# Kernel tuning notes

Measured on AMD Instinct MI355X. Metric: run time of the kernel, lower is better.

## Reference

```python
"""One inference step of a 2-layer hybrid decoder trunk with parallel head groups.

Each layer: h = RMSNorm(x); one combined input projection h @ w_in whose columns
are partitioned among three parallel branches (all reading the same h):
  A  multi-scale causal pooling mixer (PoolFormer style), width W_A = 256:
     4 channel groups of 64, trailing-window means over 2/4/8/16 positions
     (cumulative-sum form) minus the token, per-group 64x64 linear map,
     per-channel scale, SiLU gate path.
  B  Conformer convolution module, width W_B = 384 (6 heads x 64):
     GLU(pointwise) -> causal depthwise conv width 31 -> LayerNorm over
     channels -> swish, SiLU gate path.
  C  short gated convolution, width W_C = 384 (6 heads x 64):
     B * conv3(C * x_in), SiLU gate path.
Branch outputs are concatenated (1024) -> one output projection -> residual add.
Then per-layer embedding: x += (p[i] @ w_ple[i]) * sigmoid(x @ w_ple_gate[i]).
Final RMSNorm.

Inputs:
  x_prompt (BATCH, SEQ, D_MODEL), x_sample (DEC_BATCH, DEC_SEQ, D_MODEL)
  state_pool  (DEPTH, DEC_BATCH, 15, 256)  last 15 pooling-input rows
  state_conv  (DEPTH, DEC_BATCH, 30, 384)  last 30 GLU-output rows (Conformer conv)
  state_sconv (DEPTH, DEC_BATCH, 2, 384)   last 2 gated rows C*x_in (short conv)
  p_prompt (DEPTH, BATCH, SEQ, 256), p_sample (DEPTH, DEC_BATCH, DEC_SEQ, 256)
  weights (leading DEPTH axis for per-layer ones)
Returns tuple:
  (y_prompt (BATCH, SEQ, D_MODEL), y_sample (DEC_BATCH, DEC_SEQ, D_MODEL),
   new_state_pool_prompt  (DEPTH, BATCH, 15, 256),
   new_state_pool_sample  (DEPTH, DEC_BATCH, 15, 256),
   new_state_conv_prompt  (DEPTH, BATCH, 30, 384),
   new_state_conv_sample  (DEPTH, DEC_BATCH, 30, 384),
   new_state_sconv_prompt (DEPTH, BATCH, 2, 384),
   new_state_sconv_sample (DEPTH, DEC_BATCH, 2, 384))
"""
import jax, jax.numpy as jnp
from jax import lax
import numpy as np

D_MODEL = 1024
BATCH = 8
SEQ = 2048
DEPTH = 2
DEC_BATCH = 128
DEC_SEQ = 1
PAST_LEN = 16384

MIX_WIDTH = D_MODEL
W_A = D_MODEL // 4
W_B = 3 * D_MODEL // 8
W_C = MIX_WIDTH - W_A - W_B
POOL_WINDOWS = (2, 4, 8, 16)
N_POOL_GROUPS = 4
POOL_GROUP = W_A // N_POOL_GROUPS
POOL_HIST = max(POOL_WINDOWS) - 1
CONV_B_WIDTH = 31
CONV_C_WIDTH = 3
PLE_DIM = 256
EPS = 1e-6
IN_COLS = 2 * W_A + 3 * W_B + 4 * W_C


def _rmsnorm(x, g):
    xf = x.astype(jnp.float32)
    y = xf * lax.rsqrt(jnp.mean(xf * xf, axis=-1, keepdims=True) + EPS)
    return (y * g.astype(jnp.float32)).astype(x.dtype)


def _layernorm(x, g, b):
    xf = x.astype(jnp.float32)
    mu = jnp.mean(xf, axis=-1, keepdims=True)
    xc = xf - mu
    var = jnp.mean(xc * xc, axis=-1, keepdims=True)
    y = xc * lax.rsqrt(var + EPS) * g.astype(jnp.float32) + b.astype(jnp.float32)
    return y.astype(x.dtype)


def _causal_dwconv(hist, u, w):
    """hist (B, K-1, C), u (B, T, C), w (K, C) -> out (B, T, C), new hist (B, K-1, C)."""
    k, c = w.shape
    z = jnp.concatenate([hist.astype(u.dtype), u], axis=1)
    out = lax.conv_general_dilated(
        z, w.astype(u.dtype)[:, None, :], window_strides=(1,), padding='VALID',
        dimension_numbers=('NWC', 'WIO', 'NWC'), feature_group_count=c)
    return out, z[:, z.shape[1] - (k - 1):]


def _pool_mixer(hist, v, pos0, w_mix, scale):
    """Causal multi-scale pooling: per channel group, trailing-window mean minus token.
    hist (B, 15, W_A), v (B, T, W_A); pos0 = absolute position of v[:, 0]."""
    bsz, t_len, _ = v.shape
    z = jnp.concatenate([hist.astype(v.dtype), v], axis=1)
    zf = z.astype(jnp.float32)
    cs = jnp.concatenate([jnp.zeros((bsz, 1, W_A), jnp.float32),
                          jnp.cumsum(zf, axis=1)], axis=1)
    t = jnp.arange(t_len)
    outs = []
    for g, w in enumerate(POOL_WINDOWS):
        csg = cs[:, :, g * POOL_GROUP:(g + 1) * POOL_GROUP]
        s = csg[:, POOL_HIST + 1:POOL_HIST + 1 + t_len] - csg[:, POOL_HIST + 1 - w:POOL_HIST + 1 - w + t_len]
        cnt = jnp.minimum(w, pos0 + t + 1).astype(jnp.float32)
        outs.append(s / cnt[None, :, None])
    pooled = jnp.concatenate(outs, axis=-1) - v.astype(jnp.float32)
    pooled = pooled.reshape(bsz, t_len, N_POOL_GROUPS, POOL_GROUP)
    mixed = jnp.einsum('btgc,gcd->btgd', pooled, w_mix.astype(jnp.float32))
    mixed = mixed.reshape(bsz, t_len, W_A) * scale.astype(jnp.float32)
    return mixed.astype(v.dtype), z[:, z.shape[1] - POOL_HIST:]


def _layer(x, pe, h_pool, h_conv, h_sconv, pos0, norm_g, w_in, w_pool_mix, pool_scale,
           conv_b_w, conv_b_b, ln_b_g, ln_b_b, sconv_w, w_out, w_ple, w_ple_gate):
    h = _rmsnorm(x, norm_g)
    proj = h @ w_in
    sizes = [W_A, W_A, W_B, W_B, W_B, W_C, W_C, W_C, W_C]
    idx = [int(i) for i in np.cumsum(sizes)[:-1]]
    v_a, z_a, a_b, g_b, z_b, x_c, b_c, c_c, z_c = jnp.split(proj, idx, axis=-1)
    y_a, n_pool = _pool_mixer(h_pool, v_a, pos0, w_pool_mix, pool_scale)
    y_a = y_a * jax.nn.silu(z_a)
    u_b = a_b * jax.nn.sigmoid(g_b)
    c_b, n_conv = _causal_dwconv(h_conv, u_b, conv_b_w)
    c_b = c_b + conv_b_b
    y_b = jax.nn.silu(_layernorm(c_b, ln_b_g, ln_b_b)) * jax.nn.silu(z_b)
    u_c = c_c * x_c
    s_c, n_sconv = _causal_dwconv(h_sconv, u_c, sconv_w)
    y_c = b_c * s_c * jax.nn.silu(z_c)
    y = jnp.concatenate([y_a, y_b, y_c], axis=-1) @ w_out
    x = x + y
    gate = jax.nn.sigmoid((x @ w_ple_gate).astype(jnp.float32)).astype(x.dtype)
    x = x + (pe @ w_ple) * gate
    return x, n_pool, n_conv, n_sconv


def setup_inputs(seed: int = 0) -> dict:
    key = jax.random.key(seed)
    ks = jax.random.split(key, 24)
    f32 = jnp.float32
    nrm = lambda k, s, sc: jax.random.normal(k, s, f32) * sc
    return {
        "x_prompt": nrm(ks[0], (BATCH, SEQ, D_MODEL), 1.0),
        "x_sample": nrm(ks[1], (DEC_BATCH, DEC_SEQ, D_MODEL), 1.0),
        "state_pool": nrm(ks[2], (DEPTH, DEC_BATCH, POOL_HIST, W_A), 1.0),
        "state_conv": nrm(ks[3], (DEPTH, DEC_BATCH, CONV_B_WIDTH - 1, W_B), 0.5),
        "state_sconv": nrm(ks[4], (DEPTH, DEC_BATCH, CONV_C_WIDTH - 1, W_C), 1.0),
        "p_prompt": nrm(ks[5], (DEPTH, BATCH, SEQ, PLE_DIM), 1.0),
        "p_sample": nrm(ks[6], (DEPTH, DEC_BATCH, DEC_SEQ, PLE_DIM), 1.0),
        "norm_g": 1.0 + nrm(ks[7], (DEPTH, D_MODEL), 0.02),
        "w_in": nrm(ks[8], (DEPTH, D_MODEL, IN_COLS), D_MODEL ** -0.5),
        "w_pool_mix": nrm(ks[9], (DEPTH, N_POOL_GROUPS, POOL_GROUP, POOL_GROUP), POOL_GROUP ** -0.5),
        "pool_scale": 1.0 + nrm(ks[10], (DEPTH, W_A), 0.02),
        "conv_b_w": nrm(ks[11], (DEPTH, CONV_B_WIDTH, W_B), CONV_B_WIDTH ** -0.5),
        "conv_b_b": nrm(ks[12], (DEPTH, W_B), 0.02),
        "ln_b_g": 1.0 + nrm(ks[13], (DEPTH, W_B), 0.02),
        "ln_b_b": nrm(ks[14], (DEPTH, W_B), 0.02),
        "sconv_w": nrm(ks[15], (DEPTH, CONV_C_WIDTH, W_C), CONV_C_WIDTH ** -0.5),
        "w_out": nrm(ks[16], (DEPTH, MIX_WIDTH, D_MODEL), MIX_WIDTH ** -0.5),
        "w_ple": nrm(ks[17], (DEPTH, PLE_DIM, D_MODEL), PLE_DIM ** -0.5),
        "w_ple_gate": nrm(ks[18], (DEPTH, D_MODEL, D_MODEL), D_MODEL ** -0.5),
        "final_norm_g": 1.0 + nrm(ks[19], (D_MODEL,), 0.02),
    }


def reference(x_prompt, x_sample, state_pool, state_conv, state_sconv, p_prompt, p_sample,
              norm_g, w_in, w_pool_mix, pool_scale, conv_b_w, conv_b_b, ln_b_g, ln_b_b,
              sconv_w, w_out, w_ple, w_ple_gate, final_norm_g):
    xp, xs = x_prompt, x_sample
    bp = x_prompt.shape[0]
    dt = x_prompt.dtype
    pool_p, pool_s, conv_p, conv_s, sconv_p, sconv_s = [], [], [], [], [], []
    for i in range(DEPTH):
        lw = (norm_g[i], w_in[i], w_pool_mix[i], pool_scale[i], conv_b_w[i], conv_b_b[i],
              ln_b_g[i], ln_b_b[i], sconv_w[i], w_out[i], w_ple[i], w_ple_gate[i])
        xp, a, b, c = _layer(
            xp, p_prompt[i],
            jnp.zeros((bp, POOL_HIST, W_A), dt),
            jnp.zeros((bp, CONV_B_WIDTH - 1, W_B), dt),
            jnp.zeros((bp, CONV_C_WIDTH - 1, W_C), dt),
            0, *lw)
        pool_p.append(a); conv_p.append(b); sconv_p.append(c)
        xs, a, b, c = _layer(xs, p_sample[i], state_pool[i], state_conv[i], state_sconv[i],
                             PAST_LEN, *lw)
        pool_s.append(a); conv_s.append(b); sconv_s.append(c)
    y_prompt = _rmsnorm(xp, final_norm_g)
    y_sample = _rmsnorm(xs, final_norm_g)
    return (y_prompt, y_sample,
            jnp.stack(pool_p), jnp.stack(pool_s),
            jnp.stack(conv_p), jnp.stack(conv_s),
            jnp.stack(sconv_p), jnp.stack(sconv_s))
```

## Files before the change

### kernel.hip

```cpp
#include <hip/hip_runtime.h>
#include <cstdio>
#include <cstdint>

#ifndef MK_N_LAUNCHES
#define MK_N_LAUNCHES 1
#endif

namespace pg8 {
#define PG8_LAS __attribute__((address_space(3)))
typedef unsigned short bf16_t;
typedef short bf16x8 __attribute__((ext_vector_type(8)));
typedef float f32x4 __attribute__((ext_vector_type(4)));
typedef unsigned u32x4 __attribute__((ext_vector_type(4)));
typedef unsigned u32x2 __attribute__((ext_vector_type(2)));
constexpr int BM = 256, BK = 64, HALF = 128, HTB = HALF * BK * 2  , STAGE_BYTES = 8 * HTB, NXCD = 8, WGM = 8;

__host__ __device__ __forceinline__ int lds_byte(int r, int c) { const int st = (r >> 4) * 2 + (c >> 5), rr = r & 15, cc = c & 31, ob = rr * 64 + cc * 2; return st * 1024 + (ob ^ (((ob >> 9) & 1) << 5)); }
__host__ __device__ __forceinline__ void stage_rc(int b, int& R, int& C) { const int st = b / 1024, sb = b % 1024, swz = sb ^ (((sb >> 9) & 1) << 5); R = (st >> 1) * 16 + swz / 64; C = (st & 1) * 32 + (swz % 64) / 2; }
__host__ __device__ __forceinline__ int perm32(int rho) { const int n = rho >> 4, i = rho & 15; return 8 * (i >> 2) + 4 * n + (i & 3); }

struct Unit { int pm, pn; };
struct Gemm { const bf16_t* A; const bf16_t* Bt; int M, N, K; };

struct StaticOrder {
// ... 291 lines not shown
        for (int ai = 0; ai < 2; ++ai)
#pragma unroll
            for (int m = 0; m < 4; ++m) {
                const int row = rowb + ai * 128 + m * 16;
                const f32x4* sp = (const f32x4*)(ssq + (size_t)row * 16);
                const f32x4 s0 = sp[0], s1 = sp[1], s2 = sp[2], s3 = sp[3];
                const float ss = ((s0[0] + s0[1]) + (s0[2] + s0[3])) + ((s1[0] + s1[1]) + (s1[2] + s1[3])) + ((s2[0] + s2[1]) + (s2[2] + s2[3])) + ((s3[0] + s3[1]) + (s3[2] + s3[3]));
                const float rs = __builtin_amdgcn_rsqf(ss * (1.0f / D) + EPS);
                const f32x4 h0a = acc[ai][0][m][0] * rs, h0b = acc[ai][0][m][1] * rs, h1a = acc[ai][1][m][0] * rs, h1b = acc[ai][1][m][1] * rs;
                bf16* trow = T + (size_t)row * TW + cl;
                if (ty == 0 || ty == 1 || ty == 2) {
                    f32x4 oa, ob;
                    if (ty == 0) { oa = h0a * sig4(h1a); ob = h0b * sig4(h1b); }
                    else if (ty == 1) { oa = h0a * h1a; ob = h0b * h1b; }
                    else { oa = h0a * silu4(h1a); ob = h0b * silu4(h1b); }
                    *(v4u*)(trow + oc0) = pack8(oa, ob);
                    if (has_state && ty != 2) {
                        float* p = (ty == 0) ? state_ptr(out, layer, row, 30, 384, O_CONVP, O_CONVS) : state_ptr(out, layer, row, 2, 384, O_SCP, O_SCS);
                        if (p) { *(f32x4*)(p + sc0 + cl) = oa; *(f32x4*)(p + sc0 + cl + 4) = ob; }
                    }
                } else if (ty == 3) {
                    *(v4u*)(trow + oc0) = pack8(h0a, h0b); *(v4u*)(trow + oc1) = pack8(h1a, h1b);
                    if (has_state) { float* p = state_ptr(out, layer, row, 15, 256, O_POOLP, O_POOLS);
                        if (p) { *(f32x4*)(p + cl) = h0a; *(f32x4*)(p + cl + 4) = h0b; *(f32x4*)(p + 128 + cl) = h1a; *(f32x4*)(p + 128 + cl + 4) = h1b; } }
                } else if (ty == 4) {
                    *(v4u*)(trow + oc0) = pack8(silu4(h0a), silu4(h0b)); *(v4u*)(trow + oc1) = pack8(silu4(h1a), silu4(h1b));
                } else {
                    *(v4u*)(trow + oc0) = pack8(silu4(h0a), silu4(h0b));
                }
            }
    }
};

struct EpiOut {
    static constexpr bool PERM = true, AFTER_DRAIN = false;
    const float* xp; const float* xs; float* xres; bf16* xb; int layer;
    __device__ __forceinline__ void operator()(const f32x4 (&acc)[2][2][4][2], const Unit& u, int wr, int wc, int fr, int fq) const {
        const int cl = u.pn * 256 + wc * 32 + 8 * fq, rowb = u.pm * 256 + wr * 64 + fr;
#pragma unroll
        for (int ai = 0; ai < 2; ++ai)
#pragma unroll
            for (int m = 0; m < 4; ++m) {
                const int row = rowb + ai * 128 + m * 16;
                if (row < MROWS) {
                    const float* rin = (layer == 0) ? (row < MP ? xp + (size_t)row * D : xs + (size_t)(row - MP) * D) : xres + (size_t)row * D;
#pragma unroll
                    for (int bj = 0; bj < 2; ++bj) { const int col = cl + bj * 128;
                        const f32x4 a = *(const f32x4*)(rin + col), b = *(const f32x4*)(rin + col + 4);
                        const f32x4 v0 = acc[ai][bj][m][0] + a, v1 = acc[ai][bj][m][1] + b;
                        float* o = xres + (size_t)row * D + col; *(f32x4*)o = v0; *(f32x4*)(o + 4) = v1;
                        *(v4u*)(xb + (size_t)row * D + col) = pack8(v0, v1); }
                }
            }
    }
};

struct EpiPlain {
    static constexpr bool PERM = true, AFTER_DRAIN = false;
    bf16* O;
    __device__ __forceinline__ void operator()(const f32x4 (&acc)[2][2][4][2], const Unit& u, int wr, int wc, int fr, int fq) const {
        const int cl = u.pn * 256 + wc * 32 + 8 * fq, rowb = u.pm * 256 + wr * 64 + fr;
#pragma unroll
        for (int ai = 0; ai < 2; ++ai)
#pragma unroll
            for (int m = 0; m < 4; ++m) { const int row = rowb + ai * 128 + m * 16;
#pragma unroll
                for (int bj = 0; bj < 2; ++bj) *(v4u*)(O + (size_t)row * D + cl + bj * 128) = pack8(acc[ai][bj][m][0], acc[ai][bj][m][1]); }
    }
};

struct EpiGate {
    static constexpr bool PERM = true, AFTER_DRAIN = false;
    float* xres; const bf16* ple; bf16* xb; float* ssq;
    __device__ __forceinline__ void operator()(const f32x4 (&acc)[2][2][4][2], const Unit& u, int wr, int wc, int fr, int fq) const {
        const int cl = u.pn * 256 + wc * 32 + 8 * fq, rowb = u.pm * 256 + wr * 64 + fr;
#pragma unroll
        for (int ai = 0; ai < 2; ++ai)
#pragma unroll
            for (int m = 0; m < 4; ++m) {
                const int row = rowb + ai * 128 + m * 16;
                const bool valid = row < MROWS;
                float ss = 0.f;
#pragma unroll
                for (int bj = 0; bj < 2; ++bj) { const int col = cl + bj * 128;
                    float* o = xres + (size_t)row * D + col;
                    f32x4 a = (f32x4){0.f, 0.f, 0.f, 0.f}, b = a;
                    if (valid) { a = *(const f32x4*)o; b = *(const f32x4*)(o + 4); }
                    const v4u pw = *(const v4u*)(ple + (size_t)row * D + col);
                    const f32x4 pa = (f32x4){bf_lo(pw.x), bf_hi(pw.x), bf_lo(pw.y), bf_hi(pw.y)}, pb = (f32x4){bf_lo(pw.z), bf_hi(pw.z), bf_lo(pw.w), bf_hi(pw.w)};
                    const f32x4 v0 = a + pa * sig4(acc[ai][bj][m][0]), v1 = b + pb * sig4(acc[ai][bj][m][1]);
                    ss += (v0[0] * v0[0] + v0[1] * v0[1]) + (v0[2] * v0[2] + v0[3] * v0[3]) + (v1[0] * v1[0] + v1[1] * v1[1]) + (v1[2] * v1[2] + v1[3] * v1[3]);
                    if (valid) { *(f32x4*)o = v0; *(f32x4*)(o + 4) = v1; *(v4u*)(xb + (size_t)row * D + col) = pack8(v0, v1); }
                }
                ss += __shfl_xor(ss, 16); ss += __shfl_xor(ss, 32);
                if (fq == 0) ssq[(size_t)row * 16 + u.pn * 4 + wc] = ss;
            }
    }
};

__device__ __forceinline__ int in_half_src(int hh) {
    const int t = hh >> 1, h = hh & 1;
    if (t < 3) return (h ? 896 : 512) + 128 * t;
    if (t < 6) return (h ? 1664 : 2432) + 128 * (t - 3);
    if (t < 9) return (h ? 2816 : 2048) + 128 * (t - 6);
    if (t == 9) return h ? 128 : 0;
    if (t == 10) return h ? 384 : 256;
    if (t == 11) return h ? 1408 : 1280;
    return 1536;
}
__device__ __forceinline__ void p0_transpose_item(const float* W, int K, int N, int src_n0, bf16* WT, int dst_row0, const float* gscale, LAS float* scr, int k0, int lane) {
#pragma unroll 8
    for (int i = 0; i < 32; ++i) { const int kk = 2 * i + (lane >> 5); float w = W[(size_t)(k0 + kk) * N + src_n0 + (lane & 31)]; if (gscale) w *= gscale[k0 + kk]; scr[kk * 33 + (lane & 31)] = w; }
    LDS_WAIT(); asm volatile("" ::: "memory");
    const int c = lane & 7;
#pragma unroll
    for (int j = 0; j < 4; ++j) { const int n = (lane >> 3) + 8 * j; const LAS float* s = scr + (8 * c) * 33 + n;
        v4u o; o.x = pk2(s[0 * 33], s[1 * 33]); o.y = pk2(s[2 * 33], s[3 * 33]); o.z = pk2(s[4 * 33], s[5 * 33]); o.w = pk2(s[6 * 33], s[7 * 33]);
        *(GAS v4u*)(WT + (size_t)(dst_row0 + n) * K + k0 + 8 * c) = o; }
    LDS_WAIT(); asm volatile("" ::: "memory");
}
__device__ __forceinline__ void p0_prologue(Frame& F, const Args& A) {
    LAS float* scr = (LAS float*)(F.lds + RING_OFF + F.wave * 16384);
    const int gw = F.vcu * NWAVES + F.wave, NGW = F.G * NWAVES;
    constexpr int I_IN = 16 * 104, I_SQ = 16 * 32, I_PLE = 4 * 32, I_L = I_IN + 2 * I_SQ + I_PLE, NITEMS = 2 * I_L;
    for (int it = gw; it < NITEMS; it += NGW) {
        const int l = it / I_L; int r = it % I_L;
// ... 19 lines not shown
        const int l = it / MROWS, m = it % MROWS;
        const float* prow = m < MP ? A.in[I_PP] + ((size_t)l * MP + m) * PLED : A.in[I_PS] + ((size_t)l * NS + (m - MP)) * PLED;
        const f32x4 v = ((const GAS f32x4*)prow)[F.lane];
        ((GAS v2u*)(ws_bf(F, WS_PE + l * PE_STRIDE) + (size_t)m * PLED))[F.lane] = (v2u){pk2(v.x, v.y), pk2(v.z, v.w)};
    }
    { const int gt0 = F.vcu * (NWAVES * 64) + F.tid, NGT0 = F.G * NWAVES * 64;
      for (int i = gt0; i < 2 * NS * (192 + 128 + 192); i += NGT0) {
          if (i < 2 * NS * 192) { const int ls = i / 192, ch = 2 * (i % 192), l = ls / NS;
              const float* st = A.in[I_SCONV] + (size_t)ls * 30 * WB + ch; const float* cw = A.in[I_CBW] + (size_t)l * 31 * WB + ch;
              f32x2 a = *(const GAS f32x2*)(A.in[I_CBB] + l * WB + ch);
#pragma unroll 10
              for (int k = 0; k < 30; ++k) a += *(const GAS f32x2*)(cw + k * WB) * *(const GAS f32x2*)(st + k * WB);
              *(GAS f32x2*)((float*)(F.ws + WS_PSB) + (size_t)ls * WB + ch) = a; }
          else if (i < 2 * NS * 320) { const int i2 = i - 2 * NS * 192, ls = i2 / 128, cp = i2 % 128, ch = 2 * cp, w = 2 << (cp >> 5);
              const float* st = A.in[I_SPOOL] + (size_t)ls * 15 * WA + ch; f32x2 a = (f32x2){0.f, 0.f};
              for (int j = 1; j < w; ++j) a += *(const GAS f32x2*)(st + (15 - j) * WA);
              *(GAS f32x2*)((float*)(F.ws + WS_PSA) + (size_t)ls * WA + ch) = a; }
          else { const int i2 = i - 2 * NS * 320, ls = i2 / 192, ch = 2 * (i2 % 192), l = ls / NS;
              const float* st = A.in[I_SSCONV] + (size_t)ls * 2 * WC + ch; const float* w = A.in[I_SCW] + (size_t)l * 3 * WC + ch;
              *(GAS f32x2*)((float*)(F.ws + WS_PSC) + (size_t)ls * WC + ch) = *(const GAS f32x2*)w * *(const GAS f32x2*)st + *(const GAS f32x2*)(w + WC) * *(const GAS f32x2*)(st + WC); }
      } }
    const int gt = F.vcu * (NWAVES * 64) + F.tid, NGT = F.G * NWAVES * 64;
    for (int i = gt; i < 2 * NS * 14 * 64; i += NGT) { const int ls = i / (14 * 64), r = i % (14 * 64);
        ((GAS f32x4*)(F.out + O_POOLS + (size_t)ls * 15 * 256))[r] = ((const GAS f32x4*)(A.in[I_SPOOL] + (size_t)ls * 15 * 256 + 256))[r]; }
    for (int i = gt; i < 2 * NS * 29 * 96; i += NGT) { const int ls = i / (29 * 96), r = i % (29 * 96);
        ((GAS f32x4*)(F.out + O_CONVS + (size_t)ls * 30 * 384))[r] = ((const GAS f32x4*)(A.in[I_SCONV] + (size_t)ls * 30 * 384 + 384))[r]; }
    for (int i = gt; i < 2 * NS * 96; i += NGT) { const int ls = i / 96, r = i % 96;
        ((GAS f32x4*)(F.out + O_SCS + (size_t)ls * 2 * 384))[r] = ((const GAS f32x4*)(A.in[I_SSCONV] + (size_t)ls * 2 * 384 + 384))[r]; }
}

__device__ __forceinline__ int opaque0() { int z; asm volatile("s_mov_b32 %0, 0" : "=s"(z)); return z; }
__device__ __forceinline__ f32x2 ldbf2(const bf16* p) { const unsigned u = *(const GAS unsigned*)p; return (f32x2){bf_lo(u), bf_hi(u)}; }
typedef short bf16x8_t __attribute__((ext_vector_type(8)));
constexpr int MX_CWS = 0, MX_UBS = 47616, MX_VAS = 82944, MX_CB = 98816, MX_PLB = 123392, MX_END = 131840, PLB_LD = 264;
constexpr int MX_NCH_UB = 46 * 48, MX_NCH = MX_NCH_UB + 31 * 32;
static_assert(MX_END <= LDSCTL_OFF, "mixer LDS map");
__device__ __forceinline__ void mixer_phase(Frame& F, const Args& A, int layer) {
    LAS float* CWS = (LAS float*)(F.lds + MX_CWS);
    LAS unsigned* UBS = (LAS unsigned*)(F.lds + MX_UBS);
    LAS unsigned* VAS = (LAS unsigned*)(F.lds + MX_VAS);
    LAS float* CB = (LAS float*)(F.lds + MX_CB);
    LAS bf16* PLB = (LAS bf16*)(F.lds + MX_PLB);
    const bf16* T = ws_bf(F, WS_T); bf16* Y = ws_bf(F, WS_Y);
    const int tid = F.tid + opaque0(), lane = tid & 63, wave = F.wave, fr = lane & 15, fq = lane >> 4;
    { const GAS f32x4* cwg = (const GAS f32x4*)(A.in[I_CBW] + (size_t)layer * 31 * WB);
      for (int i = tid; i < 31 * 96; i += 512) ((LAS f32x4*)CWS)[i] = cwg[i]; }
    bf16x8_t wf[2][2];
    { const float* wm = A.in[I_WMIX] + (size_t)layer * 16384 + (size_t)(wave >> 1) * 4096;
#pragma unroll
      for (int a = 0; a < 2; ++a)
#pragma unroll
          for (int ks = 0; ks < 2; ++ks) { const float* p = wm + (32 * ks + 8 * fq) * 64 + 16 * (2 * (wave & 1) + a) + fr;
              v4u w; w.x = pk2(p[0], p[64]); w.y = pk2(p[128], p[192]); w.z = pk2(p[256], p[320]); w.w = pk2(p[384], p[448]); wf[a][ks] = __builtin_bit_cast(bf16x8_t, w); } }
    const float* cbias = A.in[I_CBB] + layer * WB; const float* lg = A.in[I_LNG] + layer * WB; const float* lb = A.in[I_LNB] + layer * WB;
    const float* sw = A.in[I_SCW] + layer * 3 * WC; const float* psc = A.in[I_PSCALE] + layer * WA;
    const float* PSB = (const float*)(F.ws + WS_PSB) + (size_t)layer * NS * WB; const float* PSA = (const float*)(F.ws + WS_PSA) + (size_t)layer * NS * WA; const float* PSC = (const float*)(F.ws + WS_PSC) + (size_t)layer * NS * WC;
    v4u pf[7];
#define MX_PREFETCH(uu) do { const int r0_ = (uu) * 16, t0_ = r0_ & 2047; _Pragma("unroll") for (int i_ = 0; i_ < 7; ++i_) { const int c_ = tid + 512 * i_; v4u v_ = (v4u){0u, 0u, 0u, 0u}; \
        if (c_ < MX_NCH_UB) { const int j_ = c_ / 48, cc_ = c_ % 48; if (t0_ - 30 + j_ >= 0) v_ = *(const GAS v4u*)(T + (size_t)(r0_ - 30 + j_) * TW + T_UB + cc_ * 8); } \
        else if (c_ < MX_NCH) { const int c2_ = c_ - MX_NCH_UB, j_ = c2_ >> 5, cc_ = c2_ & 31; if (t0_ - 15 + j_ >= 0) v_ = *(const GAS v4u*)(T + (size_t)(r0_ - 15 + j_) * TW + T_VA + cc_ * 8); } \
        pf[i_] = v_; } } while (0)
    int u = blockIdx.x;
    if (u < 1024) MX_PREFETCH(u);
    for (; u < 1032; u += gridDim.x) {
        const bool smp = u >= 1024;
        const int row0 = smp ? MP + (u - 1024) * 16 : u * 16;
        const int t0 = smp ? 0 : (row0 & 2047);
        __syncthreads();
        if (!smp) {
#pragma unroll
            for (int i = 0; i < 7; ++i) { const int c = tid + 512 * i;
                if (c < MX_NCH_UB) *(LAS v4u*)(UBS + 4 * c) = pf[i]; else if (c < MX_NCH) *(LAS v4u*)(VAS + 4 * (c - MX_NCH_UB)) = pf[i]; }
        }
        { const int un = u + gridDim.x; if (un < 1024) MX_PREFETCH(un); }
        __syncthreads();
        if (tid < 384) {
            const int tz = tid + opaque0(), cp = tz % 192, tb = tz / 192, ch = 2 * cp;
            if (!smp) {
                const f32x2 bias = *(const GAS f32x2*)(cbias + ch);
                const LAS unsigned* ub = UBS + (8 * tb) * 192 + cp;
                f32x2 in[38];
#pragma unroll
                for (int j = 0; j < 38; ++j) { const unsigned w = ub[j * 192]; in[j] = (f32x2){bf_lo(w), bf_hi(w)}; }
                f32x2 a[8];
#pragma unroll
                for (int i = 0; i < 8; ++i) a[i] = bias;
#pragma unroll
                for (int k = 0; k < 31; ++k) { const f32x2 w = *(const LAS f32x2*)(CWS + k * WB + ch);
#pragma unroll
                    for (int i = 0; i < 8; ++i) a[i] += w * in[i + k]; }
#pragma unroll
                for (int i = 0; i < 8; ++i) *(LAS f32x2*)(CB + (8 * tb + i) * WB + ch) = a[i];
            } else {
                const f32x2 w30 = *(const LAS f32x2*)(CWS + 30 * WB + ch);
#pragma unroll
                for (int i = 0; i < 8; ++i) { const int s = (u - 1024) * 16 + 8 * tb + i;
                    *(LAS f32x2*)(CB + (8 * tb + i) * WB + ch) = *(const GAS f32x2*)(PSB + (size_t)s * WB + ch) + w30 * ldbf2(T + (size_t)(MP + s) * TW + T_UB + ch); }
            }
        }
        { const int lz = lane + opaque0();
#pragma unroll
          for (int q = 0; q < 4; ++q) { const int wt = wave + 8 * q, g = wt & 3, tk = 2 * (wt >> 2) + (lz >> 5), cp = 32 * g + (lz & 31), w = 2 << g;
              f32x2 s, v;
              if (!smp) { const LAS unsigned* vr = VAS + (15 + tk) * 128 + cp; const unsigned x0 = vr[0]; v = (f32x2){bf_lo(x0), bf_hi(x0)}; s = v;
                  for (int j = 1; j < w; ++j) { const unsigned x = vr[-j * 128]; s += (f32x2){bf_lo(x), bf_hi(x)}; }
                  const int t = t0 + tk; s = s * (1.0f / (float)(w < t + 1 ? w : t + 1)); }
              else { const int sq = (u - 1024) * 16 + tk; v = ldbf2(T + (size_t)(MP + sq) * TW + T_VA + 2 * cp); s = (*(const GAS f32x2*)(PSA + (size_t)sq * WA + 2 * cp) + v) * (1.0f / (float)w); }
              s = s - v;
              *(LAS unsigned*)(PLB + tk * PLB_LD + 2 * cp) = pk2(s.x, s.y); } }
        __syncthreads();
        const int tze = tid + opaque0();
        unsigned eu0[6], eu1[6], eu2[6], ebz[6];
#pragma unroll
        for (int q = 0; q < 6; ++q) { const int task = tze + 512 * q, tk = task / 192, cp = task % 192, ch = 2 * cp, row = row0 + tk, t = t0 + tk;
            const bf16* p = T + (size_t)row * TW + T_UC + ch;
            eu0[q] = *(const GAS unsigned*)p; ebz[q] = *(const GAS unsigned*)(p + (T_BZ - T_UC));
            eu1[q] = (!smp && t >= 1) ? *(const GAS unsigned*)(p - TW) : 0u; eu2[q] = (!smp && t >= 2) ? *(const GAS unsigned*)(p - 2 * TW) : 0u; }
        { const int lz = lane + opaque0();
#pragma unroll
          for (int q = 0; q < 2; ++q) { const int tk = 2 * wave + q, row = row0 + tk;
            f32x2 x[3]; float s = 0.f;
#pragma unroll
            for (int j = 0; j < 3; ++j) { x[j] = *(LAS f32x2*)(CB + tk * WB + 128 * j + 2 * lz); s += x[j].x + x[j].y; }
            const float mean = wave_sum(s) * (1.0f / WB); float s2 = 0.f;
#pragma unroll
            for (int j = 0; j < 3; ++j) { x[j] = x[j] - mean; s2 += x[j].x * x[j].x + x[j].y * x[j].y; }
            const float rstd = __builtin_amdgcn_rsqf(wave_sum(s2) * (1.0f / WB) + EPS);
#pragma unroll
            for (int j = 0; j < 3; ++j) { const int ch = 128 * j + 2 * lz;
                const f32x2 g = *(const GAS f32x2*)(lg + ch), b = *(const GAS f32x2*)(lb + ch), z = ldbf2(T + (size_t)row * TW + T_SZB + ch);
                const f32x2 y = x[j] * rstd * g + b;
                *(GAS unsigned*)(Y + (size_t)row * D + WA + ch) = pk2(siluf_(y.x) * z.x, siluf_(y.y) * z.y); }
          } }
        { const int g = wave >> 1;
          const bf16x8_t p0 = *(const LAS bf16x8_t*)(PLB + fr * PLB_LD + 64 * g + 8 * fq), p1 = *(const LAS bf16x8_t*)(PLB + fr * PLB_LD + 64 * g + 32 + 8 * fq);
#pragma unroll
          for (int a = 0; a < 2; ++a) {
              f32x4 acc = (f32x4){0.f, 0.f, 0.f, 0.f};
              acc = __builtin_amdgcn_mfma_f32_16x16x32_bf16(wf[a][0], p0, acc, 0, 0, 0);
              acc = __builtin_amdgcn_mfma_f32_16x16x32_bf16(wf[a][1], p1, acc, 0, 0, 0);
              const int ch = 64 * g + 16 * (2 * (wave & 1) + a) + 4 * fq, row = row0 + fr;
              const f32x4 sc = *(const GAS f32x4*)(psc + ch); const v2u zz = *(const GAS v2u*)(T + (size_t)row * TW + T_SZA + ch);
              *(GAS v2u*)(Y + (size_t)row * D + ch) = (v2u){pk2(acc[0] * sc[0] * bf_lo(zz.x), acc[1] * sc[1] * bf_hi(zz.x)), pk2(acc[2] * sc[2] * bf_lo(zz.y), acc[3] * sc[3] * bf_hi(zz.y))}; } }
#pragma unroll
        for (int q = 0; q < 6; ++q) { const int task = tze + 512 * q, tk = task / 192, cp = task % 192, ch = 2 * cp, row = row0 + tk;
            const f32x2 w2 = *(const GAS f32x2*)(sw + 2 * WC + ch); f32x2 s = w2 * (f32x2){bf_lo(eu0[q]), bf_hi(eu0[q])};
            if (!smp) s += *(const GAS f32x2*)(sw + ch) * (f32x2){bf_lo(eu2[q]), bf_hi(eu2[q])} + *(const GAS f32x2*)(sw + WC + ch) * (f32x2){bf_lo(eu1[q]), bf_hi(eu1[q])};
            else s += *(const GAS f32x2*)(PSC + (size_t)(row - MP) * WC + ch);
            *(GAS unsigned*)(Y + (size_t)row * D + WA + WB + ch) = pk2(s.x * bf_lo(ebz[q]), s.y * bf_hi(ebz[q])); }
    }
#undef MX_PREFETCH
    __syncthreads();
}

template <int MODE, int KSTEPS  >
__device__ __forceinline__ void skinny_task(Frame& F, int task, const bf16* A, const bf16* Bt, int K, const float* xin, float* xres, bf16* ob, const bf16* ple, float* ssq) {
    const int tid = F.tid + opaque0(), lane = tid & 63, wave = F.wave, fr = lane & 15, fq = lane >> 4;
    const int rb = task >> 4, cb = task & 15;
    LAS float* P = (LAS float*)(F.lds + RING_OFF);
    const bf16* ap = A + (size_t)(rb * 16 + fr) * K + wave * (KSTEPS * 32) + 8 * fq;
    const bf16* bp = Bt + (size_t)(cb * 64 + fr) * K + wave * (KSTEPS * 32) + 8 * fq;
    bf16x8_t af[KSTEPS], bfr[4][KSTEPS];
#pragma unroll
    for (int ks = 0; ks < KSTEPS; ++ks) { af[ks] = *(const GAS bf16x8_t*)(ap + 32 * ks);
#pragma unroll
        for (int ct = 0; ct < 4; ++ct) bfr[ct][ks] = *(const GAS bf16x8_t*)(bp + (size_t)(16 * ct) * K + 32 * ks); }
    __syncthreads();
#pragma unroll
    for (int ct = 0; ct < 4; ++ct) { f32x4 acc = (f32x4){0.f, 0.f, 0.f, 0.f};
#pragma unroll
        for (int ks = 0; ks < KSTEPS; ++ks) acc = __builtin_amdgcn_mfma_f32_16x16x32_bf16(bfr[ct][ks], af[ks], acc, 0, 0, 0);
        *(LAS f32x4*)(P + (wave * 16 + fr) * 64 + 16 * ct + 4 * fq) = acc; }
    __syncthreads();
    const int r = tid >> 5, c2 = (tid & 31) * 2;
    f32x2 v = (f32x2){0.f, 0.f};
#pragma unroll
    for (int w = 0; w < 8; ++w) v += *(const LAS f32x2*)(P + (w * 16 + r) * 64 + c2);
    const int row = MP + rb * 16 + r, col = cb * 64 + c2;
    if (MODE == 0) { const f32x2 x = *(const GAS f32x2*)(xin + (size_t)(rb * 16 + r) * D + col); v += x;
        *(GAS f32x2*)(xres + (size_t)row * D + col) = v; *(GAS unsigned*)(ob + (size_t)row * D + col) = pk2(v.x, v.y); }
    else if (MODE == 1) { *(GAS unsigned*)(ob + (size_t)row * D + col) = pk2(v.x, v.y); }
    else { const f32x2 x = *(const GAS f32x2*)(xres + (size_t)row * D + col), p = ldbf2(ple + (size_t)row * D + col);
        v = x + p * (f32x2){sigmoidf_(v.x), sigmoidf_(v.y)};
        *(GAS f32x2*)(xres + (size_t)row * D + col) = v; *(GAS unsigned*)(ob + (size_t)row * D + col) = pk2(v.x, v.y);
        float ss = v.x * v.x + v.y * v.y;
#pragma unroll
        for (int o = 1; o < 32; o <<= 1) ss += __shfl_xor(ss, o);
        if ((tid & 31) == 0) ssq[(size_t)row * 16 + cb] = ss; }
}

__device__ __forceinline__ void final_norm_phase(Frame& F, const Args& A) {
    const int gw = F.vcu * NWAVES + F.wave, NGW = F.G * NWAVES;
    const float* SSQ = (const float*)(F.ws + WS_SSQ);
    f32x4 g[4];
#pragma unroll
    for (int j = 0; j < 4; ++j) g[j] = ((const GAS f32x4*)A.in[I_FNG])[F.lane + 64 * j];
    for (int m = gw; m < MROWS; m += NGW) {
        float s = (F.lane < 16) ? SSQ[(size_t)m * 16 + F.lane] : 0.f;
        s = wave_sum(s);
        const float rs = __builtin_amdgcn_rsqf(s * (1.0f / D) + EPS);
        GAS f32x4* xr = (GAS f32x4*)(F.out + (size_t)m * D) + F.lane;
#pragma unroll
        for (int j = 0; j < 4; ++j) { const f32x4 v = xr[64 * j]; xr[64 * j] = v * rs * g[j]; }
    }
}

__global__ void __launch_bounds__(NWAVES * 64, 2) mk_fwd(Args args) {
    extern __shared__ __attribute__((aligned(16))) unsigned char lds[];
    Frame F;
    F.lds = (LAS unsigned char*)lds;
    F.MISC = (volatile LAS unsigned*)(F.lds + MISC_OFF);
    F.tid = threadIdx.x; F.lane = F.tid & 63; F.wave = __builtin_amdgcn_readfirstlane(F.tid >> 6);
    F.G = gridDim.x; { const int bx = blockIdx.x; F.vcu = (F.G % 8 == 0) ? (bx % 8) * (F.G / 8) + bx / 8 : bx; }
    F.ws = args.ws; F.out = args.out;
    F.ctl = (gu32*)(args.ws + WS_CTL);
    for (int u = F.tid; u < (LDS_BYTES - LDSCTL_OFF) / 4; u += NWAVES * 64) ((LAS unsigned*)(F.lds + LDSCTL_OFF))[u] = 0u;
    __syncthreads();
    XcdBarrier bar; bar.bar = (unsigned*)(F.ctl + CW_BAR); bar.x = 0; bar.st = nullptr;
    if (N_LAUNCHES == 1) bar = xcd_barrier_post((unsigned*)(F.ctl + CW_BAR), F.MISC + 8);
#define GRID_BAR() do { if (N_LAUNCHES == 1) xcd_barrier(bar); } while (0)
    const int lo = args.ph_lo, hi = args.ph_hi;
#define IN(k) (lo <= (k) && (k) < hi)
#define BOTH(k) (IN(k) && IN((k) + 1))
    float* SSQ = (float*)(F.ws + WS_SSQ);
    if (IN(0)) {
#ifndef SKIP_P0
        p0_prologue(F, args);
#endif
        if (BOTH(0)) GRID_BAR(); }
#pragma unroll 1
    for (int l = 0; l < 2; ++l) {
        const int pb = 1 + 4 * l;
        bf16* XBA = ws_bf(F, WS_XBA); bf16* XBB = ws_bf(F, WS_XBB);
        if (IN(pb)) {
            pg8::Gemm g{XBA, ws_bf(F, WS_WIN + l * WIN_STRIDE), MT, NIN, D}; pg8::StaticOrder S; S.init(MT, NIN, F.G, (int)blockIdx.x);
            EpiIn E{ws_bf(F, WS_T), SSQ, F.out, l};
#ifndef SKIP_GIN
            pg8::gemm_phase<EpiIn, pg8::StaticOrder, PG8_ALIGN, PG8_SP2>(F.lds + RING_OFF, g, S, E);
#endif
            if (BOTH(pb)) GRID_BAR();
        }
        if (IN(pb + 1)) {
#ifndef SKIP_MIX
            mixer_phase(F, args, l);
#endif
            if (BOTH(pb + 1)) GRID_BAR(); }
        if (IN(pb + 2)) {
#ifndef SKIP_SKINNY
            for (int task = (int)blockIdx.x; task < 256; task += (int)gridDim.x) {
              if (task < 128) skinny_task<0, 4>(F, task, ws_bf(F, WS_Y) + (size_t)MP * D, ws_bf(F, WS_WOUT + l * W1K_STRIDE), D, l == 0 ? args.in[I_XS] : F.out + (size_t)MP * D, F.out, XBB, nullptr, nullptr);
              else skinny_task<1, 1>(F, task - 128, ws_bf(F, WS_PE + l * PE_STRIDE) + (size_t)MP * PLED, ws_bf(F, WS_WPLE + l * WPLE_STRIDE), PLED, nullptr, nullptr, ws_bf(F, WS_PLEO), nullptr, nullptr);
              __syncthreads(); }
#endif
            { pg8::Gemm g{ws_bf(F, WS_Y), ws_bf(F, WS_WOUT + l * W1K_STRIDE), MP, D, D}; pg8::StaticOrder S; S.init(MP, D, F.G, (int)blockIdx.x);
              EpiOut E{args.in[I_XP], args.in[I_XS], F.out, XBB, l};
#ifndef SKIP_GOUT
              pg8::gemm_phase<EpiOut, pg8::StaticOrder, PG8_ALIGN, PG8_SP2>(F.lds + RING_OFF, g, S, E);
#endif
            }
            { pg8::Gemm g{ws_bf(F, WS_PE + l * PE_STRIDE), ws_bf(F, WS_WPLE + l * WPLE_STRIDE), MP, D, PLED}; pg8::StaticOrder S; S.init(MP, D, F.G, (int)blockIdx.x);
              EpiPlain E{ws_bf(F, WS_PLEO)};
#ifndef SKIP_GPLE
              pg8::gemm_phase<EpiPlain, pg8::StaticOrder, PG8_ALIGN, PG8_SP2>(F.lds + RING_OFF, g, S, E);
#endif
            }
            if (BOTH(pb + 2)) GRID_BAR();
        }
        if (IN(pb + 3)) {
#ifndef SKIP_SKINNY
            for (int task = (int)blockIdx.x; task < 128; task += (int)gridDim.x) {
              skinny_task<2, 4>(F, task, XBB + (size_t)MP * D, ws_bf(F, WS_WG + l * W1K_STRIDE), D, nullptr, F.out, XBA, ws_bf(F, WS_PLEO), SSQ);
              __syncthreads(); }
#endif
            pg8::Gemm g{XBB, ws_bf(F, WS_WG + l * W1K_STRIDE), MP, D, D}; pg8::StaticOrder S; S.init(MP, D, F.G, (int)blockIdx.x);
            EpiGate E{F.out, ws_bf(F, WS_PLEO), XBA, SSQ};
#ifndef SKIP_GGATE
            pg8::gemm_phase<EpiGate, pg8::StaticOrder, PG8_ALIGN, PG8_SP2>(F.lds + RING_OFF, g, S, E);
#endif
            if (BOTH(pb + 3)) GRID_BAR();
        }
    }
#ifndef SKIP_FN
    if (IN(9)) final_norm_phase(F, args);
#endif
#undef IN
#undef BOTH
}

extern "C" void kernel_launch(void* const* d_in, const int* in_sizes, int n_in, void* d_out, int out_size, void* d_ws, size_t ws_size, hipStream_t stream) {
    static int grid = 0;
    if (grid == 0) {
        if (n_in != 20 || out_size != (int)O_END || ws_size < WS_END) { fprintf(stderr, "kernel_launch: unexpected shapes: n_in %d out %d ws %zu\n", n_in, out_size, ws_size); grid = -1; return; }
        int dev = 0, cus = 0, per_cu = 0;
        if (hipGetDevice(&dev) != hipSuccess || hipDeviceGetAttribute(&cus, hipDeviceAttributeMultiprocessorCount, dev) != hipSuccess) { grid = -1; return; }
        if (hipFuncSetAttribute((const void*)mk_fwd, hipFuncAttributeMaxDynamicSharedMemorySize, LDS_BYTES) != hipSuccess) { fprintf(stderr, "kernel_launch: hipFuncSetAttribute failed\n"); grid = -1; return; }
        if (hipOccupancyMaxActiveBlocksPerMultiprocessor(&per_cu, (const void*)mk_fwd, NWAVES * 64, LDS_BYTES) != hipSuccess || per_cu < 1)
            fprintf(stderr, "kernel_launch: occupancy query reports %d workgroups per CU\n", per_cu);
        (void)hipGetLastError();
        grid = cus;
    }
    if (grid < 0) return;
    (void)hipMemsetAsync((char*)d_ws + WS_CTL, 0, CTL_ZERO_BYTES, stream);
    Args a{};
    for (int i = 0; i < 20; ++i) a.in[i] = (const float*)d_in[i];
    a.out = (float*)d_out; a.ws = (unsigned char*)d_ws;
    if (N_LAUNCHES == 1) { a.ph_lo = 0; a.ph_hi = N_PHASES; a.li = 0; hipLaunchKernelGGL(mk_fwd, dim3(grid), dim3(NWAVES * 64), LDS_BYTES, stream, a); }
    else for (int li = 0; li < N_PHASES; ++li) { a.ph_lo = li; a.ph_hi = li + 1; a.li = li; hipLaunchKernelGGL(mk_fwd, dim3(grid), dim3(NWAVES * 64), LDS_BYTES, stream, a); }
}
// ... 1 lines not shown
```

Baseline: 820.9 us.

## Carry residual stream in bf16 only, stage mixer params in LDS, hoist gate loads

Removes the fp32 residual copy: the out-projection and gate epilogues, the skinny decode tasks and the final norm now read and write the residual as bf16 in the workspace buffers, instead of keeping both an fp32 and a bf16 copy. The intent is to roughly halve epilogue memory traffic. The mixer also stages its per-layer bias, LayerNorm, short-conv and pool-scale parameters in LDS and issues the gate (z) loads early so they overlap the prefetch. The trade-off is lower precision, since rounding to bf16 now accumulates across layers, and the row-validity guards are dropped.

```diff
diff --git a/kernel.hip b/kernel.hip
--- a/kernel.hip
+++ b/kernel.hip
@@ -347,25 +347,20 @@
     }
 };
 
+__device__ __forceinline__ void unpack8(const v4u w, f32x4& a, f32x4& b) { a = (f32x4){bf_lo(w.x), bf_hi(w.x), bf_lo(w.y), bf_hi(w.y)}; b = (f32x4){bf_lo(w.z), bf_hi(w.z), bf_lo(w.w), bf_hi(w.w)}; }
 struct EpiOut {
     static constexpr bool PERM = true, AFTER_DRAIN = false;
-    const float* xp; const float* xs; float* xres; bf16* xb; int layer;
+    const bf16* xin; bf16* xout;
     __device__ __forceinline__ void operator()(const f32x4 (&acc)[2][2][4][2], const Unit& u, int wr, int wc, int fr, int fq) const {
         const int cl = u.pn * 256 + wc * 32 + 8 * fq, rowb = u.pm * 256 + wr * 64 + fr;
 #pragma unroll
         for (int ai = 0; ai < 2; ++ai)
 #pragma unroll
             for (int m = 0; m < 4; ++m) {
-                const int row = rowb + ai * 128 + m * 16;
-                if (row < MROWS) {
-                    const float* rin = (layer == 0) ? (row < MP ? xp + (size_t)row * D : xs + (size_t)(row - MP) * D) : xres + (size_t)row * D;
-#pragma unroll
-                    for (int bj = 0; bj < 2; ++bj) { const int col = cl + bj * 128;
-                        const f32x4 a = *(const f32x4*)(rin + col), b = *(const f32x4*)(rin + col + 4);
-                        const f32x4 v0 = acc[ai][bj][m][0] + a, v1 = acc[ai][bj][m][1] + b;
-                        float* o = xres + (size_t)row * D + col; *(f32x4*)o = v0; *(f32x4*)(o + 4) = v1;
-                        *(v4u*)(xb + (size_t)row * D + col) = pack8(v0, v1); }
-                }
+                const size_t ro = (size_t)(rowb + ai * 128 + m * 16) * D + cl;
+#pragma unroll
+                for (int bj = 0; bj < 2; ++bj) { f32x4 a, b; unpack8(*(const v4u*)(xin + ro + bj * 128), a, b);
+                    *(v4u*)(xout + ro + bj * 128) = pack8(acc[ai][bj][m][0] + a, acc[ai][bj][m][1] + b); }
             }
     }
 };
@@ -386,27 +381,20 @@
 
 struct EpiGate {
     static constexpr bool PERM = true, AFTER_DRAIN = false;
-    float* xres; const bf16* ple; bf16* xb; float* ssq;
+    const bf16* xin; const bf16* ple; bf16* xout; float* ssq;
     __device__ __forceinline__ void operator()(const f32x4 (&acc)[2][2][4][2], const Unit& u, int wr, int wc, int fr, int fq) const {
         const int cl = u.pn * 256 + wc * 32 + 8 * fq, rowb = u.pm * 256 + wr * 64 + fr;
 #pragma unroll
         for (int ai = 0; ai < 2; ++ai)
 #pragma unroll
             for (int m = 0; m < 4; ++m) {
-                const int row = rowb + ai * 128 + m * 16;
-                const bool valid = row < MROWS;
+                const int row = rowb + ai * 128 + m * 16; const size_t ro = (size_t)row * D + cl;
                 float ss = 0.f;
 #pragma unroll
-                for (int bj = 0; bj < 2; ++bj) { const int col = cl + bj * 128;
-                    float* o = xres + (size_t)row * D + col;
-                    f32x4 a = (f32x4){0.f, 0.f, 0.f, 0.f}, b = a;
-                    if (valid) { a = *(const f32x4*)o; b = *(const f32x4*)(o + 4); }
-                    const v4u pw = *(const v4u*)(ple + (size_t)row * D + col);
-                    const f32x4 pa = (f32x4){bf_lo(pw.x), bf_hi(pw.x), bf_lo(pw.y), bf_hi(pw.y)}, pb = (f32x4){bf_lo(pw.z), bf_hi(pw.z), bf_lo(pw.w), bf_hi(pw.w)};
+                for (int bj = 0; bj < 2; ++bj) { f32x4 a, b, pa, pb; unpack8(*(const v4u*)(xin + ro + bj * 128), a, b); unpack8(*(const v4u*)(ple + ro + bj * 128), pa, pb);
                     const f32x4 v0 = a + pa * sig4(acc[ai][bj][m][0]), v1 = b + pb * sig4(acc[ai][bj][m][1]);
                     ss += (v0[0] * v0[0] + v0[1] * v0[1]) + (v0[2] * v0[2] + v0[3] * v0[3]) + (v1[0] * v1[0] + v1[1] * v1[1]) + (v1[2] * v1[2] + v1[3] * v1[3]);
-                    if (valid) { *(f32x4*)o = v0; *(f32x4*)(o + 4) = v1; *(v4u*)(xb + (size_t)row * D + col) = pack8(v0, v1); }
-                }
+                    *(v4u*)(xout + ro + bj * 128) = pack8(v0, v1); }
                 ss += __shfl_xor(ss, 16); ss += __shfl_xor(ss, 32);
                 if (fq == 0) ssq[(size_t)row * 16 + u.pn * 4 + wc] = ss;
             }
@@ -492,7 +480,7 @@
 __device__ __forceinline__ int opaque0() { int z; asm volatile("s_mov_b32 %0, 0" : "=s"(z)); return z; }
 __device__ __forceinline__ f32x2 ldbf2(const bf16* p) { const unsigned u = *(const GAS unsigned*)p; return (f32x2){bf_lo(u), bf_hi(u)}; }
 typedef short bf16x8_t __attribute__((ext_vector_type(8)));
-constexpr int MX_CWS = 0, MX_UBS = 47616, MX_VAS = 82944, MX_CB = 98816, MX_PLB = 123392, MX_END = 131840, PLB_LD = 264;
+constexpr int MX_CWS = 0, MX_UBS = 47616, MX_VAS = 82944, MX_CB = 98816, MX_PLB = 123392, MX_PRM = 131840, MX_END = MX_PRM + 2560 * 4, PLB_LD = 264;
 constexpr int MX_NCH_UB = 46 * 48, MX_NCH = MX_NCH_UB + 31 * 32;
 static_assert(MX_END <= LDSCTL_OFF, "mixer LDS map");
 __device__ __forceinline__ void mixer_phase(Frame& F, const Args& A, int layer) {
@@ -501,10 +489,15 @@
     LAS unsigned* VAS = (LAS unsigned*)(F.lds + MX_VAS);
     LAS float* CB = (LAS float*)(F.lds + MX_CB);
     LAS bf16* PLB = (LAS bf16*)(F.lds + MX_PLB);
+    LAS float* PRM = (LAS float*)(F.lds + MX_PRM);
+    LAS float* cbias = PRM; LAS float* lg = PRM + 384; LAS float* lb = PRM + 768; LAS float* sw = PRM + 1152; LAS float* psc = PRM + 2304;
     const bf16* T = ws_bf(F, WS_T); bf16* Y = ws_bf(F, WS_Y);
     const int tid = F.tid + opaque0(), lane = tid & 63, wave = F.wave, fr = lane & 15, fq = lane >> 4;
     { const GAS f32x4* cwg = (const GAS f32x4*)(A.in[I_CBW] + (size_t)layer * 31 * WB);
-      for (int i = tid; i < 31 * 96; i += 512) ((LAS f32x4*)CWS)[i] = cwg[i]; }
+      for (int i = tid; i < 31 * 96; i += 512) ((LAS f32x4*)CWS)[i] = cwg[i];
+      if (tid < 384) { cbias[tid] = A.in[I_CBB][layer * WB + tid]; lg[tid] = A.in[I_LNG][layer * WB + tid]; lb[tid] = A.in[I_LNB][layer * WB + tid]; }
+      for (int i = tid; i < 3 * 384; i += 512) sw[i] = A.in[I_SCW][layer * 3 * WC + i];
+      if (tid < 256) psc[tid] = A.in[I_PSCALE][layer * WA + tid]; }
     bf16x8_t wf[2][2];
     { const float* wm = A.in[I_WMIX] + (size_t)layer * 16384 + (size_t)(wave >> 1) * 4096;
 #pragma unroll
@@ -512,8 +505,6 @@
 #pragma unroll
           for (int ks = 0; ks < 2; ++ks) { const float* p = wm + (32 * ks + 8 * fq) * 64 + 16 * (2 * (wave & 1) + a) + fr;
               v4u w; w.x = pk2(p[0], p[64]); w.y = pk2(p[128], p[192]); w.z = pk2(p[256], p[320]); w.w = pk2(p[384], p[448]); wf[a][ks] = __builtin_bit_cast(bf16x8_t, w); } }
-    const float* cbias = A.in[I_CBB] + layer * WB; const float* lg = A.in[I_LNG] + layer * WB; const float* lb = A.in[I_LNB] + layer * WB;
-    const float* sw = A.in[I_SCW] + layer * 3 * WC; const float* psc = A.in[I_PSCALE] + layer * WA;
     const float* PSB = (const float*)(F.ws + WS_PSB) + (size_t)layer * NS * WB; const float* PSA = (const float*)(F.ws + WS_PSA) + (size_t)layer * NS * WA; const float* PSC = (const float*)(F.ws + WS_PSC) + (size_t)layer * NS * WC;
     v4u pf[7];
 #define MX_PREFETCH(uu) do { const int r0_ = (uu) * 16, t0_ = r0_ & 2047; _Pragma("unroll") for (int i_ = 0; i_ < 7; ++i_) { const int c_ = tid + 512 * i_; v4u v_ = (v4u){0u, 0u, 0u, 0u}; \
@@ -532,12 +523,20 @@
             for (int i = 0; i < 7; ++i) { const int c = tid + 512 * i;
                 if (c < MX_NCH_UB) *(LAS v4u*)(UBS + 4 * c) = pf[i]; else if (c < MX_NCH) *(LAS v4u*)(VAS + 4 * (c - MX_NCH_UB)) = pf[i]; }
         }
+        const int tze = tid + opaque0();
+        unsigned zb[2][3]; v2u zz[2];
+#pragma unroll
+        for (int q = 0; q < 2; ++q)
+#pragma unroll
+            for (int j = 0; j < 3; ++j) zb[q][j] = *(const GAS unsigned*)(T + (size_t)(row0 + 2 * wave + q) * TW + T_SZB + 128 * j + 2 * (tze & 63));
+#pragma unroll
+        for (int a = 0; a < 2; ++a) zz[a] = *(const GAS v2u*)(T + (size_t)(row0 + (tze & 15)) * TW + T_SZA + 64 * (wave >> 1) + 16 * (2 * (wave & 1) + a) + 4 * ((tze & 63) >> 4));
         { const int un = u + gridDim.x; if (un < 1024) MX_PREFETCH(un); }
         __syncthreads();
         if (tid < 384) {
             const int tz = tid + opaque0(), cp = tz % 192, tb = tz / 192, ch = 2 * cp;
             if (!smp) {
-                const f32x2 bias = *(const GAS f32x2*)(cbias + ch);
+                const f32x2 bias = *(const LAS f32x2*)(cbias + ch);
                 const LAS unsigned* ub = UBS + (8 * tb) * 192 + cp;
                 f32x2 in[38];
 #pragma unroll
@@ -569,7 +568,6 @@
               s = s - v;
               *(LAS unsigned*)(PLB + tk * PLB_LD + 2 * cp) = pk2(s.x, s.y); } }
         __syncthreads();
-        const int tze = tid + opaque0();
         unsigned eu0[6], eu1[6], eu2[6], ebz[6];
 #pragma unroll
         for (int q = 0; q < 6; ++q) { const int task = tze + 512 * q, tk = task / 192, cp = task % 192, ch = 2 * cp, row = row0 + tk, t = t0 + tk;
@@ -588,9 +586,9 @@
             const float rstd = __builtin_amdgcn_rsqf(wave_sum(s2) * (1.0f / WB) + EPS);
 #pragma unroll
             for (int j = 0; j < 3; ++j) { const int ch = 128 * j + 2 * lz;
-                const f32x2 g = *(const GAS f32x2*)(lg + ch), b = *(const GAS f32x2*)(lb + ch), z = ldbf2(T + (size_t)row * TW + T_SZB + ch);
+                const f32x2 g = *(const LAS f32x2*)(lg + ch), b = *(const LAS f32x2*)(lb + ch);
                 const f32x2 y = x[j] * rstd * g + b;
-                *(GAS unsigned*)(Y + (size_t)row * D + WA + ch) = pk2(siluf_(y.x) * z.x, siluf_(y.y) * z.y); }
+                *(GAS unsigned*)(Y + (size_t)row * D + WA + ch) = pk2(siluf_(y.x) * bf_lo(zb[q][j]), siluf_(y.y) * bf_hi(zb[q][j])); }
           } }
         { const int g = wave >> 1;
           const bf16x8_t p0 = *(const LAS bf16x8_t*)(PLB + fr * PLB_LD + 64 * g + 8 * fq), p1 = *(const LAS bf16x8_t*)(PLB + fr * PLB_LD + 64 * g + 32 + 8 * fq);
@@ -600,12 +598,12 @@
               acc = __builtin_amdgcn_mfma_f32_16x16x32_bf16(wf[a][0], p0, acc, 0, 0, 0);
               acc = __builtin_amdgcn_mfma_f32_16x16x32_bf16(wf[a][1], p1, acc, 0, 0, 0);
               const int ch = 64 * g + 16 * (2 * (wave & 1) + a) + 4 * fq, row = row0 + fr;
-              const f32x4 sc = *(const GAS f32x4*)(psc + ch); const v2u zz = *(const GAS v2u*)(T + (size_t)row * TW + T_SZA + ch);
-              *(GAS v2u*)(Y + (size_t)row * D + ch) = (v2u){pk2(acc[0] * sc[0] * bf_lo(zz.x), acc[1] * sc[1] * bf_hi(zz.x)), pk2(acc[2] * sc[2] * bf_lo(zz.y), acc[3] * sc[3] * bf_hi(zz.y))}; } }
+              const f32x4 sc = *(const LAS f32x4*)(psc + ch);
+              *(GAS v2u*)(Y + (size_t)row * D + ch) = (v2u){pk2(acc[0] * sc[0] * bf_lo(zz[a].x), acc[1] * sc[1] * bf_hi(zz[a].x)), pk2(acc[2] * sc[2] * bf_lo(zz[a].y), acc[3] * sc[3] * bf_hi(zz[a].y))}; } }
 #pragma unroll
         for (int q = 0; q < 6; ++q) { const int task = tze + 512 * q, tk = task / 192, cp = task % 192, ch = 2 * cp, row = row0 + tk;
-            const f32x2 w2 = *(const GAS f32x2*)(sw + 2 * WC + ch); f32x2 s = w2 * (f32x2){bf_lo(eu0[q]), bf_hi(eu0[q])};
-            if (!smp) s += *(const GAS f32x2*)(sw + ch) * (f32x2){bf_lo(eu2[q]), bf_hi(eu2[q])} + *(const GAS f32x2*)(sw + WC + ch) * (f32x2){bf_lo(eu1[q]), bf_hi(eu1[q])};
+            const f32x2 w2 = *(const LAS f32x2*)(sw + 2 * WC + ch); f32x2 s = w2 * (f32x2){bf_lo(eu0[q]), bf_hi(eu0[q])};
+            if (!smp) s += *(const LAS f32x2*)(sw + ch) * (f32x2){bf_lo(eu2[q]), bf_hi(eu2[q])} + *(const LAS f32x2*)(sw + WC + ch) * (f32x2){bf_lo(eu1[q]), bf_hi(eu1[q])};
             else s += *(const GAS f32x2*)(PSC + (size_t)(row - MP) * WC + ch);
             *(GAS unsigned*)(Y + (size_t)row * D + WA + WB + ch) = pk2(s.x * bf_lo(ebz[q]), s.y * bf_hi(ebz[q])); }
     }
@@ -614,7 +612,7 @@
 }
 
 template <int MODE, int KSTEPS  >
-__device__ __forceinline__ void skinny_task(Frame& F, int task, const bf16* A, const bf16* Bt, int K, const float* xin, float* xres, bf16* ob, const bf16* ple, float* ssq) {
+__device__ __forceinline__ void skinny_task(Frame& F, int task, const bf16* A, const bf16* Bt, int K, const bf16* xin, bf16* ob, const bf16* ple, float* ssq) {
     const int tid = F.tid + opaque0(), lane = tid & 63, wave = F.wave, fr = lane & 15, fq = lane >> 4;
     const int rb = task >> 4, cb = task & 15;
     LAS float* P = (LAS float*)(F.lds + RING_OFF);
@@ -637,12 +635,11 @@
 #pragma unroll
     for (int w = 0; w < 8; ++w) v += *(const LAS f32x2*)(P + (w * 16 + r) * 64 + c2);
     const int row = MP + rb * 16 + r, col = cb * 64 + c2;
-    if (MODE == 0) { const f32x2 x = *(const GAS f32x2*)(xin + (size_t)(rb * 16 + r) * D + col); v += x;
-        *(GAS f32x2*)(xres + (size_t)row * D + col) = v; *(GAS unsigned*)(ob + (size_t)row * D + col) = pk2(v.x, v.y); }
+    if (MODE == 0) { v += ldbf2(xin + (size_t)row * D + col); *(GAS unsigned*)(ob + (size_t)row * D + col) = pk2(v.x, v.y); }
     else if (MODE == 1) { *(GAS unsigned*)(ob + (size_t)row * D + col) = pk2(v.x, v.y); }
-    else { const f32x2 x = *(const GAS f32x2*)(xres + (size_t)row * D + col), p = ldbf2(ple + (size_t)row * D + col);
+    else { const f32x2 x = ldbf2(xin + (size_t)row * D + col), p = ldbf2(ple + (size_t)row * D + col);
         v = x + p * (f32x2){sigmoidf_(v.x), sigmoidf_(v.y)};
-        *(GAS f32x2*)(xres + (size_t)row * D + col) = v; *(GAS unsigned*)(ob + (size_t)row * D + col) = pk2(v.x, v.y);
+        *(GAS unsigned*)(ob + (size_t)row * D + col) = pk2(v.x, v.y);
         float ss = v.x * v.x + v.y * v.y;
 #pragma unroll
         for (int o = 1; o < 32; o <<= 1) ss += __shfl_xor(ss, o);
@@ -651,7 +648,7 @@
 
 __device__ __forceinline__ void final_norm_phase(Frame& F, const Args& A) {
     const int gw = F.vcu * NWAVES + F.wave, NGW = F.G * NWAVES;
-    const float* SSQ = (const float*)(F.ws + WS_SSQ);
+    const float* SSQ = (const float*)(F.ws + WS_SSQ); const bf16* XB = ws_bf(F, WS_XBA);
     f32x4 g[4];
 #pragma unroll
     for (int j = 0; j < 4; ++j) g[j] = ((const GAS f32x4*)A.in[I_FNG])[F.lane + 64 * j];
@@ -659,9 +656,10 @@
         float s = (F.lane < 16) ? SSQ[(size_t)m * 16 + F.lane] : 0.f;
         s = wave_sum(s);
         const float rs = __builtin_amdgcn_rsqf(s * (1.0f / D) + EPS);
-        GAS f32x4* xr = (GAS f32x4*)(F.out + (size_t)m * D) + F.lane;
-#pragma unroll
-        for (int j = 0; j < 4; ++j) { const f32x4 v = xr[64 * j]; xr[64 * j] = v * rs * g[j]; }
+        const GAS v2u* xr = (const GAS v2u*)(XB + (size_t)m * D) + F.lane;
+        GAS f32x4* yr = (GAS f32x4*)(F.out + (size_t)m * D) + F.lane;
+#pragma unroll
+        for (int j = 0; j < 4; ++j) { const v2u w = xr[64 * j]; yr[64 * j] = (f32x4){bf_lo(w.x), bf_hi(w.x), bf_lo(w.y), bf_hi(w.y)} * rs * g[j]; }
     }
 }
 
@@ -708,12 +706,12 @@
         if (IN(pb + 2)) {
 #ifndef SKIP_SKINNY
             for (int task = (int)blockIdx.x; task < 256; task += (int)gridDim.x) {
-              if (task < 128) skinny_task<0, 4>(F, task, ws_bf(F, WS_Y) + (size_t)MP * D, ws_bf(F, WS_WOUT + l * W1K_STRIDE), D, l == 0 ? args.in[I_XS] : F.out + (size_t)MP * D, F.out, XBB, nullptr, nullptr);
-              else skinny_task<1, 1>(F, task - 128, ws_bf(F, WS_PE + l * PE_STRIDE) + (size_t)MP * PLED, ws_bf(F, WS_WPLE + l * WPLE_STRIDE), PLED, nullptr, nullptr, ws_bf(F, WS_PLEO), nullptr, nullptr);
+              if (task < 128) skinny_task<0, 4>(F, task, ws_bf(F, WS_Y) + (size_t)MP * D, ws_bf(F, WS_WOUT + l * W1K_STRIDE), D, XBA, XBB, nullptr, nullptr);
+              else skinny_task<1, 1>(F, task - 128, ws_bf(F, WS_PE + l * PE_STRIDE) + (size_t)MP * PLED, ws_bf(F, WS_WPLE + l * WPLE_STRIDE), PLED, nullptr, ws_bf(F, WS_PLEO), nullptr, nullptr);
               __syncthreads(); }
 #endif
             { pg8::Gemm g{ws_bf(F, WS_Y), ws_bf(F, WS_WOUT + l * W1K_STRIDE), MP, D, D}; pg8::StaticOrder S; S.init(MP, D, F.G, (int)blockIdx.x);
-              EpiOut E{args.in[I_XP], args.in[I_XS], F.out, XBB, l};
+              EpiOut E{XBA, XBB};
 #ifndef SKIP_GOUT
               pg8::gemm_phase<EpiOut, pg8::StaticOrder, PG8_ALIGN, PG8_SP2>(F.lds + RING_OFF, g, S, E);
 #endif
@@ -729,11 +727,11 @@
         if (IN(pb + 3)) {
 #ifndef SKIP_SKINNY
             for (int task = (int)blockIdx.x; task < 128; task += (int)gridDim.x) {
-              skinny_task<2, 4>(F, task, XBB + (size_t)MP * D, ws_bf(F, WS_WG + l * W1K_STRIDE), D, nullptr, F.out, XBA, ws_bf(F, WS_PLEO), SSQ);
+              skinny_task<2, 4>(F, task, XBB + (size_t)MP * D, ws_bf(F, WS_WG + l * W1K_STRIDE), D, XBB, XBA, ws_bf(F, WS_PLEO), SSQ);
               __syncthreads(); }
 #endif
             pg8::Gemm g{XBB, ws_bf(F, WS_WG + l * W1K_STRIDE), MP, D, D}; pg8::StaticOrder S; S.init(MP, D, F.G, (int)blockIdx.x);
-            EpiGate E{F.out, ws_bf(F, WS_PLEO), XBA, SSQ};
+            EpiGate E{XBB, ws_bf(F, WS_PLEO), XBA, SSQ};
 #ifndef SKIP_GGATE
             pg8::gemm_phase<EpiGate, pg8::StaticOrder, PG8_ALIGN, PG8_SP2>(F.lds + RING_OFF, g, S, E);
 #endif
```

New measurement: 699.6 us. 14.8% less time.
